# Performance work log

Measured on AMD Instinct MI355X. Metric: run time of the kernel, lower is better.

The kernel has to match this reference:

```python
import math
import jax, jax.numpy as jnp
from jax import lax
import numpy as np


D_MODEL = 2048
BATCH = 16
SEQ = 2048
DEPTH = 1

CHUNK = 64
EPS = 1e-6
SSM_WIDTH = D_MODEL // 4
SSM_GROUP = 16
SSM_GROUPS = SSM_WIDTH // SSM_GROUP
SSM_STATE = 64
MLSTM_WIDTH = D_MODEL - SSM_WIDTH
MLSTM_HEADS = 4
MLSTM_HEAD_DIM = MLSTM_WIDTH // MLSTM_HEADS
CONV_WIDTH = 4
PEER_HEADS = 8
PEER_QUERY_DIM = 256
PEER_NKEYS = 128
PEER_TOPK = 16
PEER_EXPERTS = PEER_NKEYS * PEER_NKEYS
PEER_TOKEN_BLOCK = 128
IN_SPLITS = (SSM_WIDTH, MLSTM_WIDTH, MLSTM_WIDTH, MLSTM_HEADS, MLSTM_HEADS, D_MODEL, D_MODEL)
IN_WIDTH = sum(IN_SPLITS)
IN_OFFSETS = tuple(int(o) for o in np.cumsum(IN_SPLITS)[:-1])


def rmsnorm(x, g):
    xf = x.astype(jnp.float32)
    y = xf * lax.rsqrt(jnp.mean(xf * xf, axis=-1, keepdims=True) + EPS)
    return (y * g.astype(jnp.float32)).astype(x.dtype)


def s5_branch(u, lam_re, lam_im, log_dt, b_re, b_im, c_re, c_im, d_skip, w_glu):
    bsz, seq, _ = u.shape
    f32 = jnp.float32
    uf = u.astype(f32).reshape(bsz, seq, SSM_GROUPS, SSM_GROUP)
    lam = lax.complex(lam_re.astype(f32), lam_im.astype(f32))
    dt = jnp.exp(log_dt.astype(f32))[:, None]
    a_bar = jnp.exp(lam * dt)
    b_bar = ((a_bar - 1.0) / lam)[..., None] * lax.complex(b_re.astype(f32), b_im.astype(f32))
    bu = jnp.einsum('gph,bsgh->bsgp', b_bar, uf.astype(jnp.complex64))
    a_full = jnp.broadcast_to(a_bar, bu.shape)

    def combine(left, right):
        a_l, b_l = left
        a_r, b_r = right
        return a_r * a_l, a_r * b_l + b_r

    _, states = lax.associative_scan(combine, (a_full, bu), axis=1)
    c = lax.complex(c_re.astype(f32), c_im.astype(f32))
    y = jnp.real(jnp.einsum('ghp,bsgp->bsgh', c, states)) + d_skip.astype(f32).reshape(SSM_GROUPS, SSM_GROUP) * uf
    y = jax.nn.gelu(y.reshape(bsz, seq, SSM_WIDTH)).astype(u.dtype)
    val, gate = jnp.split(y @ w_glu, 2, axis=-1)
    return val * jax.nn.sigmoid(gate)


def causal_conv(x, w, b):
    seq = x.shape[1]
    xp = jnp.pad(x, ((0, 0), (CONV_WIDTH - 1, 0), (0, 0)))
    out = b
    for j in range(CONV_WIDTH):
        out = out + xp[:, j:j + seq] * w[j]
    return out


def _to_chunks(t):
    b, s = t.shape[:2]
    t = t.reshape((b, s // CHUNK, CHUNK) + t.shape[2:])
    t = jnp.swapaxes(t, 2, 3)
    return jnp.moveaxis(t, 1, 0)


def mlstm_chunkwise(q, k, v, i_pre, logf):
    bsz, seq, nh, dk = q.shape
    dv = v.shape[-1]
    f32 = jnp.float32
    causal = jnp.tril(jnp.ones((CHUNK, CHUNK), dtype=bool))

    def step(carry, inp):
        c_prev, n_prev, m_prev = carry
        qc, kc, vc, ic, fc = inp
        bcum = jnp.cumsum(fc, axis=-1)
        log_w = bcum[..., :, None] - bcum[..., None, :] + ic[..., None, :]
        log_w = jnp.where(causal, log_w, -jnp.inf)
        log_inter = bcum + m_prev[..., None]
        m_t = jnp.maximum(log_inter, jnp.max(log_w, axis=-1))
        w = jnp.exp(log_w - m_t[..., None])
        inter = jnp.exp(log_inter - m_t)
        sw = jnp.einsum('bhtd,bhsd->bhts', qc, kc) * w
        num = jnp.einsum('bhts,bhse->bhte', sw, vc) + inter[..., None] * jnp.einsum('bhed,bhtd->bhte', c_prev, qc)
        den = jnp.sum(sw, axis=-1) + inter * jnp.einsum('bhd,bhtd->bht', n_prev, qc)
        h = num / jnp.maximum(jnp.abs(den), jnp.exp(-m_t))[..., None]
        b_last = bcum[..., -1]
        m_new = m_t[..., -1]
        w_end = jnp.exp(b_last[..., None] - bcum + ic - m_new[..., None])
        decay = jnp.exp(b_last + m_prev - m_new)
        c_new = decay[..., None, None] * c_prev + jnp.einsum('bhs,bhse,bhsd->bhed', w_end, vc, kc)
        n_new = decay[..., None] * n_prev + jnp.einsum('bhs,bhsd->bhd', w_end, kc)
        return (c_new, n_new, m_new), h

    init = (jnp.zeros((bsz, nh, dv, dk), f32), jnp.zeros((bsz, nh, dk), f32), jnp.zeros((bsz, nh), f32))
    xs = (_to_chunks(q), _to_chunks(k), _to_chunks(v), _to_chunks(i_pre), _to_chunks(logf))
    _, hs = lax.scan(step, init, xs)
    hs = jnp.swapaxes(jnp.moveaxis(hs, 0, 1), 2, 3)
    return hs.reshape(bsz, seq, nh, dv)


def mlstm_branch(xm, z, i_raw, f_raw, conv_w, conv_b, w_q, w_k, w_v, b_i, b_f, mh_gain, skip, w_proj):
    bsz, seq, _ = xm.shape
    f32 = jnp.float32
    heads = lambda t: t.reshape(bsz, seq, MLSTM_HEADS, MLSTM_HEAD_DIM)
    xc = jax.nn.silu(causal_conv(xm, conv_w, conv_b))
    q = jnp.einsum('bshd,hde->bshe', heads(xc), w_q).astype(f32)
    k = (jnp.einsum('bshd,hde->bshe', heads(xc), w_k) * MLSTM_HEAD_DIM ** -0.5).astype(f32)
    v = jnp.einsum('bshd,hde->bshe', heads(xm), w_v).astype(f32)
    i_pre = (i_raw + b_i).astype(f32)
    logf = jax.nn.log_sigmoid((f_raw + b_f).astype(f32))
    h = mlstm_chunkwise(q, k, v, i_pre, logf)
    h = jax.nn.sigmoid(heads(z).astype(f32)) * h
    mu = jnp.mean(h, axis=-1, keepdims=True)
    var = jnp.mean(jnp.square(h - mu), axis=-1, keepdims=True)
    h = ((h - mu) * lax.rsqrt(var + EPS)).reshape(bsz, seq, MLSTM_WIDTH)
    h = h * mh_gain.astype(f32) + skip.astype(f32) * xc.astype(f32)
    return h.astype(xm.dtype) @ w_proj


def peer(h, w_query, key1, key2, expert_u, expert_v):
    bsz, seq, d = h.shape
    n_tok = bsz * seq
    hk = PEER_HEADS * PEER_TOPK
    t = h.reshape(n_tok, d)
    qr = (t @ w_query).reshape(n_tok, PEER_HEADS, PEER_QUERY_DIM)
    q1, q2 = jnp.split(qr, 2, axis=-1)
    s1 = jnp.einsum('thd,hnd->thn', q1, key1).astype(jnp.float32)
    s2 = jnp.einsum('thd,hnd->thn', q2, key2).astype(jnp.float32)
    v1, i1 = lax.top_k(s1, PEER_TOPK)
    v2, i2 = lax.top_k(s2, PEER_TOPK)
    cand = (v1[..., :, None] + v2[..., None, :]).reshape(n_tok, PEER_HEADS, PEER_TOPK * PEER_TOPK)
    cand_idx = (i1[..., :, None] * PEER_NKEYS + i2[..., None, :]).reshape(n_tok, PEER_HEADS, PEER_TOPK * PEER_TOPK)
    top_s, pos = lax.top_k(cand, PEER_TOPK)
    experts = jnp.take_along_axis(cand_idx, pos, axis=-1)
    gates = jax.nn.softmax(top_s, axis=-1).astype(h.dtype)

    def block(args):
        tb, eb, gb = args
        u = jnp.take(expert_u, eb, axis=0)
        act = jax.nn.gelu(jnp.einsum('ted,td->te', u, tb)) * gb
        vv = jnp.take(expert_v, eb, axis=0)
        return jnp.einsum('te,ted->td', act, vv)

    nb = n_tok // PEER_TOKEN_BLOCK
    out = lax.map(block, (t.reshape(nb, PEER_TOKEN_BLOCK, d),
                          experts.reshape(nb, PEER_TOKEN_BLOCK, hk),
                          gates.reshape(nb, PEER_TOKEN_BLOCK, hk)))
    return out.reshape(bsz, seq, d)


def setup_inputs(seed: int = 0) -> dict:
    key = jax.random.key(seed)
    keys = jax.random.split(key, 40)
    cnt = [0]
    f32 = jnp.float32

    def nk():
        cnt[0] += 1
        return keys[cnt[0] - 1]

    def nrm(shape, scale):
        return jax.random.normal(nk(), shape, f32) * scale

    L = DEPTH
    G, P, H = SSM_GROUPS, SSM_STATE, SSM_GROUP
    hd = MLSTM_HEAD_DIM
    half = PEER_QUERY_DIM // 2
    return {
        'x': nrm((BATCH, SEQ, D_MODEL), 1.0),
        'norm1_g': 1.0 + nrm((L, D_MODEL), 0.02),
        'w_in': nrm((L, D_MODEL, IN_WIDTH), D_MODEL ** -0.5),
        'lam_re': -0.5 + nrm((L, G, P), 0.01),
        'lam_im': jnp.pi * jnp.arange(P, dtype=f32) + nrm((L, G, P), 0.01),
        'log_dt': jax.random.uniform(nk(), (L, G), f32, math.log(1e-3), math.log(1e-1)),
        'b_re': nrm((L, G, P, H), (2 * H) ** -0.5),
        'b_im': nrm((L, G, P, H), (2 * H) ** -0.5),
        'c_re': nrm((L, G, H, P), (2 * P) ** -0.5),
        'c_im': nrm((L, G, H, P), (2 * P) ** -0.5),
        'd_skip': nrm((L, SSM_WIDTH), 1.0),
        'w_glu': nrm((L, SSM_WIDTH, 2 * D_MODEL), SSM_WIDTH ** -0.5),
        'conv_w': nrm((L, CONV_WIDTH, MLSTM_WIDTH), 0.5),
        'conv_b': nrm((L, MLSTM_WIDTH), 0.02),
        'w_q': nrm((L, MLSTM_HEADS, hd, hd), hd ** -0.5),
        'w_k': nrm((L, MLSTM_HEADS, hd, hd), hd ** -0.5),
        'w_v': nrm((L, MLSTM_HEADS, hd, hd), hd ** -0.5),
        'b_i': nrm((L, MLSTM_HEADS), 0.1),
        'b_f': jnp.linspace(3.0, 6.0, MLSTM_HEADS, dtype=f32) + nrm((L, MLSTM_HEADS), 0.1),
        'mh_gain': 1.0 + nrm((L, MLSTM_WIDTH), 0.02),
        'mlstm_skip': 1.0 + nrm((L, MLSTM_WIDTH), 0.02),
        'w_mlstm_out': nrm((L, MLSTM_WIDTH, D_MODEL), MLSTM_WIDTH ** -0.5),
        'w_out': nrm((L, D_MODEL, D_MODEL), D_MODEL ** -0.5),
        'norm2_g': 1.0 + nrm((L, D_MODEL), 0.02),
        'w_query': nrm((L, D_MODEL, PEER_HEADS * PEER_QUERY_DIM), D_MODEL ** -0.5),
        'key1': nrm((L, PEER_HEADS, PEER_NKEYS, half), half ** -0.5),
        'key2': nrm((L, PEER_HEADS, PEER_NKEYS, half), half ** -0.5),
        'expert_u': nrm((L, PEER_EXPERTS, D_MODEL), D_MODEL ** -0.5),
        'expert_v': nrm((L, PEER_EXPERTS, D_MODEL), (PEER_HEADS * PEER_TOPK) ** -0.5),
        'norm_f_g': 1.0 + nrm((D_MODEL,), 0.02),
    }


def reference(x, norm1_g, w_in, lam_re, lam_im, log_dt, b_re, b_im, c_re, c_im, d_skip, w_glu,
              conv_w, conv_b, w_q, w_k, w_v, b_i, b_f, mh_gain, mlstm_skip, w_mlstm_out, w_out,
              norm2_g, w_query, key1, key2, expert_u, expert_v, norm_f_g):
    h = x
    for l in range(DEPTH):
        hn = rmsnorm(h, norm1_g[l])
        proj = hn @ w_in[l]
        u_ssm, xm, z, i_raw, f_raw, g_a, g_b = jnp.split(proj, IN_OFFSETS, axis=-1)
        y_a = s5_branch(u_ssm, lam_re[l], lam_im[l], log_dt[l], b_re[l], b_im[l],
                        c_re[l], c_im[l], d_skip[l], w_glu[l])
        y_b = mlstm_branch(xm, z, i_raw, f_raw, conv_w[l], conv_b[l], w_q[l], w_k[l], w_v[l],
                           b_i[l], b_f[l], mh_gain[l], mlstm_skip[l], w_mlstm_out[l])
        merged = jax.nn.sigmoid(g_a) * y_a + jax.nn.sigmoid(g_b) * y_b
        h = h + merged @ w_out[l]
        h = h + peer(rmsnorm(h, norm2_g[l]), w_query[l], key1[l], key2[l], expert_u[l], expert_v[l])
    return rmsnorm(h, norm_f_g)
```

## Files before the change

kernel.hip:

```cpp
#include <hip/hip_runtime.h>
#include <hip/hip_cooperative_groups.h>
#include <cstdio>
namespace cg = cooperative_groups;

#ifndef MULTI
#define MULTI 0
#endif
#ifndef PROBE13
#define PROBE13 0
#endif
#ifndef REPMASK
#define REPMASK 0
#endif

typedef unsigned short u16;
typedef __attribute__((ext_vector_type(8))) short bf16x8;
typedef __attribute__((ext_vector_type(4))) float f32x4;
typedef __attribute__((ext_vector_type(4))) unsigned u32x4;

constexpr int T = 32768, D = 2048;
constexpr int NT = 512, BK = 64, LROW = 72;
constexpr int GEMM_LDS = 2 * (256 + 128) * LROW * 2;
constexpr int LDS_BYTES = 151552;
constexpr int NPH = 18;

constexpr size_t MBy = 1u << 20;
constexpr size_t OFF_WIN = 0, OFF_WGLU = 31 * MBy, OFF_WQ = 35 * MBy, OFF_WK = 37 * MBy, OFF_WV = 39 * MBy,
                 OFF_WMO = 41 * MBy, OFF_WOUT = 47 * MBy, OFF_WQRY = 55 * MBy, OFF_KEY1 = 63 * MBy,
                 OFF_KEY2 = 63 * MBy + 512 * 1024, OFF_KMAT = 64 * MBy, OFF_EMAT = 65 * MBy, OFF_MMAT = 73 * MBy,
                 OFF_AL = 81 * MBy, OFF_GIF = 82 * MBy, OFF_GATES = 83 * MBy, OFF_V5 = 87 * MBy, OFF_X5 = 95 * MBy,
                 OFF_R1 = 100 * MBy, OFF_R2 = 228 * MBy, OFF_R3 = 324 * MBy, OFF_R6 = 420 * MBy, OFF_R7 = 452 * MBy,
                 OFF_R4 = 548 * MBy, OFF_R5 = 676 * MBy, OFF_R8 = 804 * MBy, OFF_R9 = 900 * MBy, OFF_R10 = 996 * MBy,
                 WS_END = 1012 * MBy;
constexpr size_t OFF_ESC = 81 * MBy + 128 * 1024;
constexpr size_t OFF_H1B = OFF_R2 + 64 * MBy;
constexpr size_t OFF_CTL = 81 * MBy + 512 * 1024;

struct KArgs { const float* in[30]; float* out; unsigned char* ws; int ph_lo, ph_hi; };

__device__ __forceinline__ u16 f2bf(float f) { unsigned u = __float_as_uint(f); u += 0x7fffu + ((u >> 16) & 1u); return (u16)(u >> 16); }
__device__ __forceinline__ float bf2f(u16 h) { return __uint_as_float(((unsigned)h) << 16); }
__device__ __forceinline__ float bflo(unsigned u) { return __uint_as_float(u << 16); }
__device__ __forceinline__ float bfhi(unsigned u) { return __uint_as_float(u & 0xffff0000u); }
__device__ __forceinline__ unsigned pack2(float a, float b) { return (unsigned)f2bf(a) | ((unsigned)f2bf(b) << 16); }
__device__ __forceinline__ float sigm(float x) { return 1.f / (1.f + __expf(-x)); }
__device__ __forceinline__ float gelu_t(float x) { return x * sigm(1.5957691216f * (x + 0.044715f * x * x * x)); }
__device__ __forceinline__ float wave_sum(float v) {
#pragma unroll
  for (int o = 32; o; o >>= 1) v += __shfl_xor(v, o);
  return v;
}
__device__ __forceinline__ unsigned wave_maxu(unsigned v) {
#pragma unroll
  for (int o = 32; o; o >>= 1) { unsigned t = (unsigned)__shfl_xor((int)v, o); v = t > v ? t : v; }
  return v;
}
__device__ __forceinline__ unsigned ordkey(float f) { unsigned u = __float_as_uint(f); return (u & 0x80000000u) ? ~u : (u | 0x80000000u); }


typedef __attribute__((ext_vector_type(2))) float f32x2;
__device__ __forceinline__ float wave_maxf(float v) {
#pragma unroll
  for (int o = 32; o; o >>= 1) v = fmaxf(v, __shfl_xor(v, o));
  return v;
}
__device__ __forceinline__ unsigned pk4_fp8(float4 f, float sc) {
  int w = 0;
  w = __builtin_amdgcn_cvt_pk_fp8_f32(f.x * sc, f.y * sc, w, false);
  w = __builtin_amdgcn_cvt_pk_fp8_f32(f.z * sc, f.w * sc, w, true);
  return (unsigned)w;
}
__device__ __forceinline__ void convert_fp8_rows(const float* __restrict__ src, unsigned char* __restrict__ dst, float* __restrict__ inv_scale, int nrows) {
  const int lane = threadIdx.x & 63; const int gw = blockIdx.x * 8 + (threadIdx.x >> 6); const int nw = gridDim.x * 8;
  for (int r = gw; r < nrows; r += nw) {
    const float4* p = (const float4*)(src + (size_t)r * 2048);
    float4 v[8]; float mx = 0.f;
#pragma unroll
    for (int i = 0; i < 2; ++i)
#pragma unroll
      for (int q = 0; q < 4; ++q) {
        { const f32x4 t4 = __builtin_nontemporal_load((const f32x4*)p + i * 256 + lane * 4 + q); v[i * 4 + q] = make_float4(t4[0], t4[1], t4[2], t4[3]); }
        mx = fmaxf(mx, fmaxf(fmaxf(fabsf(v[i * 4 + q].x), fabsf(v[i * 4 + q].y)), fmaxf(fabsf(v[i * 4 + q].z), fabsf(v[i * 4 + q].w))));
      }
    mx = wave_maxf(mx);
    const float sc = mx > 0.f ? 224.f / mx : 1.f;
    if (lane == 0) inv_scale[r] = 1.f / sc;
#pragma unroll
    for (int i = 0; i < 2; ++i) {
      uint4 o; o.x = pk4_fp8(v[i * 4 + 0], sc); o.y = pk4_fp8(v[i * 4 + 1], sc); o.z = pk4_fp8(v[i * 4 + 2], sc); o.w = pk4_fp8(v[i * 4 + 3], sc);
      *(uint4*)(dst + (size_t)(i * 8 + (lane >> 3)) * (16384 * 128) + (size_t)r * 128 + (lane & 7) * 16) = o;
    }
  }
}


#define XB_TMO      128
#define XB_XCNT(j)  (256  + 64 * (j))
#define XB_XSUB(j)  (1280 + 64 * (j))
#define XB_XGEN(j)  (2304 + 64 * (j))
#define XB_TOP      3328
#define XB_TOPGEN   3392
#define XCD_BAR_WORDS 3456
#define XB_SPIN_CAP (1u << 22)
#define LAS __attribute__((address_space(3)))
constexpr size_t OFF_BAR = 81 * MBy + 768 * 1024;
__device__ __forceinline__ unsigned xb_ld(unsigned* p)              { return __hip_atomic_load(p, __ATOMIC_RELAXED, __HIP_MEMORY_SCOPE_AGENT); }
__device__ __forceinline__ unsigned xb_add(unsigned* p, unsigned v) { return __hip_atomic_fetch_add(p, v, __ATOMIC_RELAXED, __HIP_MEMORY_SCOPE_AGENT); }
#define XB_SPIN(cond, bar) do { unsigned _sp = 0; while (cond) { __builtin_amdgcn_s_sleep(1); \
    if ((++_sp & 255u) == 0u) { if (xb_ld(&(bar)[XB_TMO])) break; if (_sp > XB_SPIN_CAP) { atomicAdd(&(bar)[XB_TMO], 1u); break; } } } } while (0)
struct XcdBarrier { unsigned* bar; unsigned x; volatile LAS unsigned* st; };
__device__ __forceinline__ XcdBarrier xcd_barrier_post(unsigned* bar, volatile LAS unsigned* st) {
  XcdBarrier b; b.bar = bar; b.x = (unsigned)__builtin_amdgcn_s_getreg((3 << 11) | 20) & 0xFu; b.st = st;
  if (threadIdx.x == 0) (void)xb_add(&bar[XB_XCNT(b.x)], 1u);
  return b;
}
__device__ __forceinline__ void xcd_barrier_complete(unsigned* bar, unsigned x, unsigned& nloc, unsigned& nx) {
  const unsigned G = gridDim.x * gridDim.y * gridDim.z;
  unsigned sum, cnt, mine, sp = 0u;
  for (;;) {
    sum = 0u; cnt = 0u; mine = 0u;
#pragma unroll
    for (unsigned j = 0; j < 16; ++j) { const unsigned c = xb_ld(&bar[XB_XCNT(j)]); sum += c; cnt += (c > 0u) ? 1u : 0u; mine = (j == x) ? c : mine; }
    if (sum == G) break;
    __builtin_amdgcn_s_sleep(1);
    if ((++sp & 255u) == 0u) { if (xb_ld(&bar[XB_TMO])) break; if (sp > XB_SPIN_CAP) { atomicAdd(&bar[XB_TMO], 1u); break; } }
  }
  nloc = mine > 0u ? mine : 1u; nx = cnt > 0u ? cnt : 1u;
}
__device__ __forceinline__ void xcd_barrier(const XcdBarrier& b) {
  asm volatile("s_waitcnt vmcnt(0)" ::: "memory");
  __syncthreads();
  if (threadIdx.x == 0) {
    unsigned* bar = b.bar;
    __builtin_amdgcn_s_waitcnt(0);
    unsigned nloc = b.st[0], nx = b.st[1];
    if (nloc == 0u) { xcd_barrier_complete(bar, b.x, nloc, nx); b.st[0] = nloc; b.st[1] = nx; }
    const unsigned old = xb_add(&bar[XB_XSUB(b.x)], 1u);
    const unsigned gen = old / nloc;
    if (old + 1u == (gen + 1u) * nloc) {
      __builtin_amdgcn_fence(__ATOMIC_RELEASE, "agent");
      asm volatile("s_waitcnt vmcnt(0)" ::: "memory");
      const unsigned og = xb_add(&bar[XB_TOP], 1u);
      const unsigned tg = og / nx;
      if (og + 1u == (tg + 1u) * nx) xb_add(&bar[XB_TOPGEN], 1u);
      else XB_SPIN(xb_ld(&bar[XB_TOPGEN]) == tg, bar);
      __builtin_amdgcn_fence(__ATOMIC_ACQUIRE, "agent");
      xb_add(&bar[XB_XGEN(b.x)], 1u);
      asm volatile("s_waitcnt vmcnt(0)" ::: "memory");
    } else {
      XB_SPIN(xb_ld(&bar[XB_XGEN(b.x)]) == gen, bar);
      __builtin_amdgcn_fence(__ATOMIC_ACQUIRE, "agent");
      asm volatile("s_waitcnt vmcnt(0)" ::: "memory");
    }
  }
  __syncthreads();
}

__device__ __forceinline__ unsigned xcc_id() { return (unsigned)__builtin_amdgcn_s_getreg((3 << 11) | 20) & 0xFu; }
__device__ __forceinline__ void census(const KArgs& a) {
  if (threadIdx.x == 0) {
    unsigned* ctl = (unsigned*)(a.ws + OFF_CTL);
    const unsigned x = xcc_id();
    const unsigned r = atomicAdd(&ctl[x], 1u);
    ctl[16 + blockIdx.x] = (x << 16) | r;
// ... 156 lines not shown
    const u16* sa = lds + st * (BM + BN) * LROW + (wm * (BM / WM) + l15) * LROW + quad * 8;
    const u16* sb = lds + st * (BM + BN) * LROW + BM * LROW + (wn * (BN / WN) + l15) * LROW + quad * 8;
#pragma unroll
    for (int kk = 0; kk < 2; ++kk) {
      bf16x8 fa[TM], fb[TN];
#pragma unroll
      for (int i = 0; i < TM; ++i) fa[i] = *(const bf16x8*)(sa + i * 16 * LROW + kk * 32);
#pragma unroll
      for (int j = 0; j < TN; ++j) fb[j] = *(const bf16x8*)(sb + j * 16 * LROW + kk * 32);
#pragma unroll
      for (int i = 0; i < TM; ++i)
#pragma unroll
        for (int j = 0; j < TN; ++j) acc[i][j] = SWAP ? __builtin_amdgcn_mfma_f32_16x16x32_bf16(fb[j], fa[i], acc[i][j], 0, 0, 0) : __builtin_amdgcn_mfma_f32_16x16x32_bf16(fa[i], fb[j], acc[i][j], 0, 0, 0);
    }
  };
  gload0(0);
  lstore0(0);
  __syncthreads();
#pragma unroll 1
  for (int kt = 0; kt < nk; ++kt) {
    const bool more = kt + 1 < nk;
    if (more) gload0((kt + 1) * BK);
    compute(kt & 1);
    if (more) lstore0((kt + 1) & 1);
    __syncthreads();
  }
}
template <int BM, int BN, int WM, int WN>
__device__ __forceinline__ void zero_acc(f32x4 (&acc)[BM / WM / 16][BN / WN / 16]) {
#pragma unroll
  for (int i = 0; i < BM / WM / 16; ++i)
#pragma unroll
    for (int j = 0; j < BN / WN / 16; ++j) acc[i][j] = (f32x4){0.f, 0.f, 0.f, 0.f};
}
template <int BM, int BN, int WM, int WN, class EF>
__device__ __forceinline__ void epilogue(f32x4 (&acc)[BM / WM / 16][BN / WN / 16], int m0, int n0, EF ef) {
  const int lane = threadIdx.x & 63, wave = threadIdx.x >> 6;
  const int wm = wave % WM, wn = wave / WM;
  const int l15 = lane & 15, quad = lane >> 4;
#pragma unroll
  for (int i = 0; i < BM / WM / 16; ++i)
#pragma unroll
    for (int j = 0; j < BN / WN / 16; ++j) ef(m0 + wm * (BM / WM) + i * 16 + quad * 4, n0 + wn * (BN / WN) + j * 16 + l15, acc[i][j]);
}

template <int BM, int BN, int WM, int WN, class EF>
__device__ __forceinline__ void epilogue_t(f32x4 (&acc)[BM / WM / 16][BN / WN / 16], int m0, int n0, EF ef) {
  const int lane = threadIdx.x & 63, wave = threadIdx.x >> 6;
  const int wm = wave % WM, wn = wave / WM;
  const int l15 = lane & 15, quad = lane >> 4;
#pragma unroll
  for (int i = 0; i < BM / WM / 16; ++i)
#pragma unroll
    for (int j = 0; j < BN / WN / 16; ++j) ef(m0 + wm * (BM / WM) + i * 16 + l15, n0 + wn * (BN / WN) + j * 16 + quad * 4, acc[i][j]);
}
__device__ __forceinline__ uint2 pack4(f32x4 v) { uint2 o; o.x = pack2(v[0], v[1]); o.y = pack2(v[2], v[3]); return o; }

template <class CM>
__device__ __forceinline__ void tconv(const float* __restrict__ src, int src_ld, int K, int N, u16* __restrict__ dst, float scale, CM colmap, float* tile) {
  const int tk = K / 64, tn = N / 64;
  for (int t = blockIdx.x; t < tk * tn; t += gridDim.x) {
    const int k0 = (t % tk) * 64, n0 = (t / tk) * 64;
#pragma unroll
    for (int i = 0; i < 8; ++i) {
      int idx = threadIdx.x + i * NT; int kk = idx >> 6, nn = idx & 63; int sc = colmap(n0 + nn);
      tile[kk * 65 + nn] = sc >= 0 ? src[(size_t)(k0 + kk) * src_ld + sc] * scale : 0.f;
    }
    __syncthreads();
#pragma unroll
    for (int i = 0; i < 8; ++i) {
      int idx = threadIdx.x + i * NT; int nn = idx >> 6, kk = idx & 63;
      dst[(size_t)(n0 + nn) * K + k0 + kk] = f2bf(tile[kk * 65 + nn]);
    }
    __syncthreads();
  }
}

__device__ __forceinline__ void rmsnorm_rows(const float* __restrict__ src, const float* __restrict__ g, u16* __restrict__ dst) {
  const int lane = threadIdx.x & 63; const int gw = blockIdx.x * 8 + (threadIdx.x >> 6); const int nw = gridDim.x * 8;
  for (int r = gw; r < T; r += nw) {
    const float4* p = (const float4*)(src + (size_t)r * D);
    float4 v[8]; float ss = 0.f;
#pragma unroll
    for (int i = 0; i < 8; ++i) { const f32x4 t4 = __builtin_nontemporal_load((const f32x4*)p + lane + i * 64); v[i] = make_float4(t4[0], t4[1], t4[2], t4[3]); ss += v[i].x * v[i].x + v[i].y * v[i].y + v[i].z * v[i].z + v[i].w * v[i].w; }
    ss = wave_sum(ss);
    const float rs = rsqrtf(ss * (1.f / D) + 1e-6f);
#pragma unroll
    for (int i = 0; i < 8; ++i) {
      float4 gg = ((const float4*)g)[lane + i * 64];
      uint2 o; o.x = pack2(v[i].x * rs * gg.x, v[i].y * rs * gg.y); o.y = pack2(v[i].z * rs * gg.z, v[i].w * rs * gg.w);
      ((uint2*)(dst + (size_t)r * D))[lane + i * 64] = o;
    }
  }
}

__device__ __forceinline__ void convert_flat(const float* __restrict__ src, u16* __restrict__ dst, size_t n8) {
  for (size_t i = (size_t)blockIdx.x * NT + threadIdx.x; i < n8; i += (size_t)gridDim.x * NT) {
    float4 a = ((const float4*)src)[2 * i], b = ((const float4*)src)[2 * i + 1];
    uint4 o; o.x = pack2(a.x, a.y); o.y = pack2(a.z, a.w); o.z = pack2(b.x, b.y); o.w = pack2(b.z, b.w);
    ((uint4*)dst)[i] = o;
  }
}

__device__ void s5_build(const KArgs& a, float* sm) {
  float* aT = sm; float* aT1 = sm + 128; float* coef = sm + 256; float* Bb = sm + 384;
  const float* lam_re = a.in[3]; const float* lam_im = a.in[4]; const float* log_dt = a.in[5];
  const float* b_re = a.in[6]; const float* b_im = a.in[7]; const float* c_re = a.in[8]; const float* c_im = a.in[9];
  u16* Kmat = (u16*)(a.ws + OFF_KMAT); u16* Emat = (u16*)(a.ws + OFF_EMAT); u16* Mmat = (u16*)(a.ws + OFF_MMAT);
  float* aL = (float*)(a.ws + OFF_AL);
  const int tid = threadIdx.x;
  for (int item = blockIdx.x; item < 32 * 64; item += gridDim.x) {
    const int g = item >> 6, tau = item & 63;
    if (tid < 64) {
      const int p = tid;
      const float lr = lam_re[g * 64 + p], li = lam_im[g * 64 + p], dt = expf(log_dt[g]);
      const double wr = (double)lr * (double)dt, wi = (double)li * (double)dt;
      const double twopi = 6.283185307179586476925;
      auto cpow = [&](int n, float& re, float& im) {
        double th = wi * n; th -= twopi * rint(th / twopi);
        float mag = expf((float)(wr * n)); float s, c; s = sinf((float)th); c = cosf((float)th);
        re = mag * c; im = mag * s;
      };
      float ar, ai; cpow(1, ar, ai);
      float nr = ar - 1.f, ni = ai; float inv = 1.f / (lr * lr + li * li);
      coef[2 * p] = (nr * lr + ni * li) * inv; coef[2 * p + 1] = (ni * lr - nr * li) * inv;
      float r0, i0, r1, i1; cpow(tau, r0, i0); cpow(tau + 1, r1, i1);
      aT[2 * p] = r0; aT[2 * p + 1] = i0; aT1[2 * p] = r1; aT1[2 * p + 1] = i1;
      if (tau == 63) { aL[(g * 64 + p) * 2] = r1; aL[(g * 64 + p) * 2 + 1] = i1; }
    }
    __syncthreads();
    for (int idx = tid; idx < 1024; idx += NT) {
      const int p = idx >> 4;
      const float br = b_re[g * 1024 + idx], bi = b_im[g * 1024 + idx];
      const float cr = coef[2 * p], ci = coef[2 * p + 1];
      Bb[2 * idx] = cr * br - ci * bi; Bb[2 * idx + 1] = cr * bi + ci * br;
    }
    __syncthreads();
    if (tid < 256) {
      const int h = tid >> 4, h2 = tid & 15; float s = 0.f;
      for (int p = 0; p < 64; ++p) {
        const float cr = c_re[g * 1024 + h * 64 + p], ci = c_im[g * 1024 + h * 64 + p];
        const float car = cr * aT[2 * p] - ci * aT[2 * p + 1], cai = cr * aT[2 * p + 1] + ci * aT[2 * p];
        s += car * Bb[2 * (p * 16 + h2)] - cai * Bb[2 * (p * 16 + h2) + 1];
      }
      Kmat[((size_t)(g * 64 + tau) * 16 + h) * 16 + h2] = f2bf(s);
    }
    for (int idx = tid; idx < 1024; idx += NT) {
      {
        const int h = idx >> 6, p = idx & 63;
        const float cr = c_re[g * 1024 + idx], ci = c_im[g * 1024 + idx];
        const float car = cr * aT1[2 * p] - ci * aT1[2 * p + 1], cai = cr * aT1[2 * p + 1] + ci * aT1[2 * p];
        const size_t base = ((size_t)g * 1024 + tau * 16 + h) * 128;
        Emat[base + p] = f2bf(car); Emat[base + 64 + p] = f2bf(-cai);
      }
      {
        const int p = idx >> 4, h2 = idx & 15; const int s = 63 - tau;
        const float br = Bb[2 * idx], bi = Bb[2 * idx + 1];
        const float mr = aT[2 * p] * br - aT[2 * p + 1] * bi, mi = aT[2 * p] * bi + aT[2 * p + 1] * br;
        Mmat[((size_t)g * 128 + p) * 1024 + s * 16 + h2] = f2bf(mr);
        Mmat[((size_t)g * 128 + 64 + p) * 1024 + s * 16 + h2] = f2bf(mi);
      }
    }
    __syncthreads();
  }
}

__device__ __forceinline__ void phase0(const KArgs& a, unsigned char* ldsb) {
// ... 557 lines not shown
  unsigned* buf = (unsigned*)ldsb + wave * (64 * 33);
  const int lr = lane >> 3, lc = lane & 7;
  for (int task = gw; task < T * 8 / 64; task += nw) {
    const size_t item0 = (size_t)task * 64;
    unsigned a1[16], a2[16];
#pragma unroll
    for (int j = 0; j < 16; ++j) { a1[j] = 0u; a2[j] = 0u; }
    auto build = [&](unsigned (&arr)[16], const int w) {
#pragma unroll 1
      for (int ch = 0; ch < 4; ++ch) {
        f32x4 v[8];
#pragma unroll
        for (int p = 0; p < 8; ++p) v[p] = *(const f32x4*)(sc + (item0 + lr + 8 * p) * 256 + w * 128 + ch * 32 + lc * 4);
#pragma unroll
        for (int p = 0; p < 8; ++p) {
          unsigned* d = buf + (lr + 8 * p) * 33 + lc * 4;
          d[0] = __float_as_uint(v[p][0]); d[1] = __float_as_uint(v[p][1]); d[2] = __float_as_uint(v[p][2]); d[3] = __float_as_uint(v[p][3]);
        }
#pragma unroll
        for (int e = 0; e < 32; ++e) {
          const float x = __uint_as_float(buf[lane * 33 + e]);
          ins16(arr, (ordkey(x) & ~127u) | (unsigned)(127 - (ch * 32 + e)));
        }
      }
    };
    build(a1, 0);
    build(a2, 1);
    unsigned* kb = buf + lane * 33;
#pragma unroll
    for (int j = 0; j < 16; ++j) { kb[j] = a1[j]; kb[16 + j] = a2[j]; }
    float v2[16];
#pragma unroll
    for (int j = 0; j < 16; ++j) v2[j] = keyval(a2[j], 127u);
    unsigned c[16];
#pragma unroll
    for (int j = 0; j < 16; ++j) c[j] = 0u;
#pragma unroll 1
    for (int ai = 0; ai < 16; ++ai) {
      const float va = keyval(kb[ai], 127u);
#pragma unroll
      for (int bi = 0; bi < 16; ++bi) ins16(c, (ordkey(va + v2[bi]) & ~255u) | (unsigned)(255 - (ai * 16 + bi)));
    }
    const float mx = keyval(c[0], 255u);
    float ev[16]; float es = 0.f; unsigned ex[16];
#pragma unroll
    for (int j = 0; j < 16; ++j) {
      ev[j] = __expf(keyval(c[j], 255u) - mx); es += ev[j];
      const int ci = 255 - (int)(c[j] & 255u);
      const unsigned k1 = kb[ci >> 4], k2 = kb[16 + (ci & 15)];
      ex[j] = (127u - (k1 & 127u)) * 128u + (127u - (k2 & 127u));
    }
    const float inv = 1.f / es;
    const size_t ob = (item0 + lane) * 16;
    uint4 o0, o1;
    o0.x = ex[0] | (ex[1] << 16); o0.y = ex[2] | (ex[3] << 16); o0.z = ex[4] | (ex[5] << 16); o0.w = ex[6] | (ex[7] << 16);
    o1.x = ex[8] | (ex[9] << 16); o1.y = ex[10] | (ex[11] << 16); o1.z = ex[12] | (ex[13] << 16); o1.w = ex[14] | (ex[15] << 16);
    *(uint4*)(eidx + ob) = o0; *(uint4*)(eidx + ob + 8) = o1;
#pragma unroll
    for (int q = 0; q < 4; ++q) *(float4*)(gates + ob + q * 4) = make_float4(ev[q * 4] * inv, ev[q * 4 + 1] * inv, ev[q * 4 + 2] * inv, ev[q * 4 + 3] * inv);
  }
}

__device__ __forceinline__ void flush_rows(const float* stg, u16* dstbase, size_t rowlen, int tok0, int tstride, int nslot, int coloff) {
  const int lane = threadIdx.x & 63;
#pragma unroll
  for (int k = 0; k < 8; ++k) {
    const int idx = k * 64 + lane; const int slot = idx >> 5, off = idx & 31;
    if (slot < nslot) {
      const float4 v = ((const float4*)stg)[idx];
      uint2 o; o.x = pack2(v.x, v.y); o.y = pack2(v.z, v.w);
      *(uint2*)(dstbase + (size_t)(tok0 + slot * tstride) * rowlen + coloff + off * 4) = o;
    }
  }
}

__device__ __forceinline__ void phase13(const KArgs& a, unsigned char* ldsb, const int emask = 0xffff) {
  const int lane = threadIdx.x & 63, wave = threadIdx.x >> 6, l15 = lane & 15, quad = lane >> 4;
  const int lr = lane >> 3, lc = lane & 7;
  const u16* eidx = (const u16*)(a.ws + OFF_EIDX); const unsigned char* Eu8 = a.ws + OFF_R2; const unsigned char* t8 = a.ws + OFF_T8;
  u16* partial = (u16*)(a.ws + OFF_R4);
  float* stg = (float*)ldsb + wave * 2048;
  unsigned char* tb = ldsb + 65536 + wave * 9216;
  const XInfo xinf = xinfo(a); const int lb = xinf.lb, nlb = xinf.nlb; const int tstride = nlb * 8;
  for (int sl = xinf.xi; sl < 16; sl += xinf.np) {
    const unsigned char* ubase = Eu8 + (size_t)sl * (16384 * 128) + lc * 16;
    const size_t coff = (size_t)sl * 128 + quad * 32;
    int tok = lb * 8 + wave;
    int e[16];
    {
      const int t0 = tok < T ? tok : T - 1;
#pragma unroll
      for (int i = 0; i < 16; ++i) e[i] = eidx[(size_t)t0 * 128 + i * 8 + lr] & emask;
    }
    int j = 0, tok0 = tok;
    for (; tok < T; tok += tstride) {
      uint4 rr[16];
#pragma unroll
      for (int i = 0; i < 16; ++i) rr[i] = *(const uint4*)(ubase + (size_t)e[i] * 128);
      const uint4* bp = (const uint4*)(t8 + (size_t)tok * 2048 + coff);
      const uint4 b0 = bp[0], b1 = bp[1];
      {
        const int ntok = tok + tstride < T ? tok + tstride : T - 1;
#pragma unroll
        for (int i = 0; i < 16; ++i) e[i] = eidx[(size_t)ntok * 128 + i * 8 + lr] & emask;
      }
      const long bk[4] = {(long)(((unsigned long)b0.y << 32) | b0.x), (long)(((unsigned long)b0.w << 32) | b0.z),
                          (long)(((unsigned long)b1.y << 32) | b1.x), (long)(((unsigned long)b1.w << 32) | b1.z)};
#pragma unroll
      for (int half = 0; half < 2; ++half) {
#pragma unroll
        for (int i = 0; i < 8; ++i) *(uint4*)(tb + (i * 8 + lr) * 144 + lc * 16) = rr[half * 8 + i];
#pragma unroll
        for (int g4 = 0; g4 < 4; ++g4) {
          const uint4* ap = (const uint4*)(tb + (g4 * 16 + l15) * 144 + quad * 32);
          const uint4 a0 = ap[0], a1 = ap[1];
          const long ak[4] = {(long)(((unsigned long)a0.y << 32) | a0.x), (long)(((unsigned long)a0.w << 32) | a0.z),
                              (long)(((unsigned long)a1.y << 32) | a1.x), (long)(((unsigned long)a1.w << 32) | a1.z)};
          f32x4 acc = (f32x4){0.f, 0.f, 0.f, 0.f};
#pragma unroll
          for (int ks = 0; ks < 4; ++ks) acc = __builtin_amdgcn_mfma_f32_16x16x32_fp8_fp8(ak[ks], bk[ks], acc, 0, 0, 0);
          if (l15 == 0) *(float4*)(stg + j * 128 + (half * 4 + g4) * 16 + quad * 4) = make_float4(acc[0], acc[1], acc[2], acc[3]);
        }
      }
      if (++j == 16) { flush_rows(stg, partial + (size_t)sl * T * 128, 128, tok0, tstride, 16, 0); j = 0; tok0 = tok + tstride; }
    }
    if (j) flush_rows(stg, partial + (size_t)sl * T * 128, 128, tok0, tstride, j, 0);
  }
}

__device__ __forceinline__ void phase14(const KArgs& a) {
  const u16* partial = (const u16*)(a.ws + OFF_R4); const u16* eidx = (const u16*)(a.ws + OFF_EIDX);
  const float* gates = (const float*)(a.ws + OFF_GATE); float* act = (float*)(a.ws + OFF_ACT);
  const float* esc = (const float*)(a.ws + OFF_ESC); const float* tsc = (const float*)(a.ws + OFF_TSC);
  for (size_t i = (size_t)blockIdx.x * NT + threadIdx.x; i < (size_t)T * 128; i += (size_t)gridDim.x * NT) {
    float s = 0.f;
#pragma unroll
    for (int sl = 0; sl < 16; ++sl) s += bf2f(partial[(size_t)sl * T * 128 + i]);
    const int e = eidx[i]; const int tok = (int)(i >> 7);
    const float d = s * esc[e] * tsc[tok];
    act[i] = gelu_t(d) * gates[i] * esc[16384 + e];
  }
}

__device__ __forceinline__ void phase15(const KArgs& a, unsigned char* ldsb) {
  const int lane = threadIdx.x & 63, wave = threadIdx.x >> 6, c16 = lane & 15, esub = lane >> 4;
  const u16* eidx = (const u16*)(a.ws + OFF_EIDX); const float* act = (const float*)(a.ws + OFF_ACT);
  const unsigned char* Ev8 = a.ws + OFF_R2 + 32 * MBy; u16* po = (u16*)(a.ws + OFF_R5);
  uint2* ent = (uint2*)ldsb + wave * 128;
  float* stg = (float*)(ldsb + 8192) + wave * 2048;
  const XInfo xinf = xinfo(a); const int lb = xinf.lb, nlb = xinf.nlb; const int tstride = nlb * 8;
  for (int sl = xinf.xi; sl < 16; sl += xinf.np) {
    const unsigned char* vbase = Ev8 + (size_t)sl * (16384 * 128) + c16 * 8;
    int j = 0, tok0 = lb * 8 + wave;
    for (int tok = lb * 8 + wave; tok < T; tok += tstride) {
      {
        const unsigned ee = *(const unsigned*)(eidx + (size_t)tok * 128 + lane * 2);
        const float2 aa = *(const float2*)(act + (size_t)tok * 128 + lane * 2);
        uint4 w; w.x = (ee & 0xffffu) * 128u; w.y = __float_as_uint(aa.x); w.z = (ee >> 16) * 128u; w.w = __float_as_uint(aa.y);
        *(uint4*)(ent + lane * 2) = w;
      }
      asm volatile("" ::: "memory");
      uint2 vv[32]; float av[32];
#pragma unroll
      for (int i = 0; i < 32; ++i) {
        const uint2 en = ent[i * 4 + esub];
        vv[i] = *(const uint2*)(vbase + en.x); av[i] = __uint_as_float(en.y);
      }
      f32x2 o2[4];
#pragma unroll
      for (int k = 0; k < 4; ++k) o2[k] = (f32x2){0.f, 0.f};
#pragma unroll
      for (int i = 0; i < 32; ++i) {
        const f32x2 p0 = __builtin_amdgcn_cvt_pk_f32_fp8((int)vv[i].x, false), p1 = __builtin_amdgcn_cvt_pk_f32_fp8((int)vv[i].x, true);
        const f32x2 p2 = __builtin_amdgcn_cvt_pk_f32_fp8((int)vv[i].y, false), p3 = __builtin_amdgcn_cvt_pk_f32_fp8((int)vv[i].y, true);
        const f32x2 a2 = (f32x2){av[i], av[i]};
        o2[0] = __builtin_elementwise_fma(a2, p0, o2[0]); o2[1] = __builtin_elementwise_fma(a2, p1, o2[1]);
        o2[2] = __builtin_elementwise_fma(a2, p2, o2[2]); o2[3] = __builtin_elementwise_fma(a2, p3, o2[3]);
      }
      float o[8] = {o2[0][0], o2[0][1], o2[1][0], o2[1][1], o2[2][0], o2[2][1], o2[3][0], o2[3][1]};
#pragma unroll
      for (int k = 0; k < 8; ++k) { o[k] += __shfl_xor(o[k], 16); o[k] += __shfl_xor(o[k], 32); }
      if (esub == 0) {
        float4* dst = (float4*)(stg + j * 128 + c16 * 8);
        dst[0] = make_float4(o[0], o[1], o[2], o[3]); dst[1] = make_float4(o[4], o[5], o[6], o[7]);
      }
      asm volatile("" ::: "memory");
      if (++j == 16) { flush_rows(stg, po, 2048, tok0, tstride, 16, sl * 128); j = 0; tok0 = tok + tstride; }
    }
    if (j) flush_rows(stg, po, 2048, tok0, tstride, j, sl * 128);
  }
}

__device__ __forceinline__ void phase16(const KArgs& a) {
  const int lane = threadIdx.x & 63; const int gw = blockIdx.x * 8 + (threadIdx.x >> 6); const int nw = gridDim.x * 8;
  const u16* po = (const u16*)(a.ws + OFF_R5); const float* g = a.in[29]; float* out = a.out;
  for (int r = gw; r < T; r += nw) {
    const uint2* p = (const uint2*)((const u16*)(a.ws + OFF_H1B) + (size_t)r * D); const uint2* q = (const uint2*)(po + (size_t)r * D);
    float4 v[8]; float ss = 0.f;
#pragma unroll
    for (int i = 0; i < 8; ++i) {
      const uint2 x = p[lane + i * 64]; const uint2 y = q[lane + i * 64];
      v[i] = make_float4(bflo(x.x) + bflo(y.x), bfhi(x.x) + bfhi(y.x), bflo(x.y) + bflo(y.y), bfhi(x.y) + bfhi(y.y));
      ss += v[i].x * v[i].x + v[i].y * v[i].y + v[i].z * v[i].z + v[i].w * v[i].w;
    }
    ss = wave_sum(ss);
    const float rs = rsqrtf(ss * (1.f / D) + 1e-6f);
#pragma unroll
    for (int i = 0; i < 8; ++i) {
      const float4 gg = ((const float4*)g)[lane + i * 64];
      const f32x4 o4 = (f32x4){v[i].x * rs * gg.x, v[i].y * rs * gg.y, v[i].z * rs * gg.z, v[i].w * rs * gg.w};
      __builtin_nontemporal_store(o4, (f32x4*)(out + (size_t)r * D) + lane + i * 64);
    }
  }
}

__global__ void __launch_bounds__(NT) mega(KArgs a) {
  extern __shared__ __attribute__((aligned(16))) unsigned char ldsb[];
  u16* lds = (u16*)ldsb;
  cg::grid_group grid = cg::this_grid();
  const int lo = a.ph_lo, hi = a.ph_hi;
  volatile LAS unsigned* bst = (volatile LAS unsigned*)(LAS unsigned char*)(ldsb + LDS_BYTES - 16);
  if (threadIdx.x < 2) bst[threadIdx.x] = 0u;
  __syncthreads();
  XcdBarrier xbar; xbar.bar = (unsigned*)(a.ws + OFF_BAR); xbar.x = 0; xbar.st = bst;
#define GSYNC(k) do { if ((k) == 0) { grid.sync(); xbar = xcd_barrier_post((unsigned*)(a.ws + OFF_BAR), bst); } else xcd_barrier(xbar); } while (0)
#define PH(k, call) if (lo <= (k) && (k) < hi) { call; if ((k) + 1 < hi) GSYNC(k); }
  PH(0, phase0(a, ldsb))
  if (lo <= 1 && 1 < hi) census(a);
  PH(1, phase1(a, lds))
  PH(2, phase2(a, lds))
  PH(3, phase3(a, lds))
  PH(4, phase4(a, lds))
  PH(5, phase5(a, lds))
  PH(6, phase6(a))
  PH(7, phase7a(a, lds))
  PH(8, phase7b(a, lds))
  PH(9, phase8(a, lds))
  PH(10, phase9(a))
  PH(11, phase10(a, lds))
  PH(12, phase11(a, lds))
  PH(13, phase12(a, ldsb))
  PH(14, phase13(a, ldsb))
  PH(15, phase14(a))
  PH(16, phase15(a, ldsb))
  PH(17, phase16(a))
#undef PH
}

extern "C" void kernel_launch(void* const* d_in, const int* in_sizes, int n_in, void* d_out, int out_size, void* d_ws, size_t ws_size,
                              hipStream_t stream) {
  static int grid_blocks = 0;
  if (!grid_blocks) {
    if (ws_size < WS_END) { fprintf(stderr, "kernel_launch: workspace too small: %zu < %zu\n", ws_size, (size_t)WS_END); grid_blocks = -1; return; }
    int dev = 0, cus = 0, per_cu = 0;
    hipGetDevice(&dev);
    hipDeviceGetAttribute(&cus, hipDeviceAttributeMultiprocessorCount, dev);
    if (hipFuncSetAttribute((const void*)mega, hipFuncAttributeMaxDynamicSharedMemorySize, LDS_BYTES) != hipSuccess)
      fprintf(stderr, "kernel_launch: hipFuncSetAttribute failed\n");
    hipOccupancyMaxActiveBlocksPerMultiprocessor(&per_cu, (const void*)mega, NT, LDS_BYTES);
    if (per_cu < 1) { fprintf(stderr, "kernel_launch: occupancy query says %d blocks per CU\n", per_cu); per_cu = 1; }
    if (per_cu > 1) per_cu = 1;
    grid_blocks = cus * per_cu;
  }
  if (grid_blocks < 0) return;
  KArgs a{};
  for (int i = 0; i < 30; ++i) a.in[i] = (const float*)d_in[i];
  a.out = (float*)d_out; a.ws = (unsigned char*)d_ws;
#if MULTI
  for (int ph = 0; ph < NPH; ++ph) {
    a.ph_lo = ph; a.ph_hi = ph + 1;
    hipLaunchKernelGGL(mega, dim3(grid_blocks), dim3(NT), LDS_BYTES, stream, a);
  }
#else
  a.ph_lo = 0; a.ph_hi = NPH;
  void* args[] = {&a};
  hipError_t e = hipLaunchCooperativeKernel((const void*)mega, dim3(grid_blocks), dim3(NT), args, LDS_BYTES, stream);
  if (e != hipSuccess) fprintf(stderr, "cooperative launch failed: %s (grid %d)\n", hipGetErrorString(e), grid_blocks);
#endif
}
```

Baseline: 5.734 ms.

## Accumulate PEER key-score slices in registers and drop nontemporal hints

In phase13, the loop over the 16 query slices now sits inside the token loop, and each wave keeps the partial scores in register accumulators. Only one partial buffer per slice-group (np of them, not 16) is written to memory. phase14 then sums only the np partial buffers that were produced. This cuts partial-score writes and reads, at the cost of more accumulator registers. Separately, nontemporal loads and stores in the fp8 conversion, rmsnorm and final-norm paths are reverted to ordinary vector accesses.

Result: no change. 5.709 ms (-0.4%).

```diff
diff --git a/kernel.hip b/kernel.hip
--- a/kernel.hip
+++ b/kernel.hip
@@ -79,7 +79,7 @@
     for (int i = 0; i < 2; ++i)
 #pragma unroll
       for (int q = 0; q < 4; ++q) {
-        { const f32x4 t4 = __builtin_nontemporal_load((const f32x4*)p + i * 256 + lane * 4 + q); v[i * 4 + q] = make_float4(t4[0], t4[1], t4[2], t4[3]); }
+        v[i * 4 + q] = p[i * 256 + lane * 4 + q];
         mx = fmaxf(mx, fmaxf(fmaxf(fabsf(v[i * 4 + q].x), fabsf(v[i * 4 + q].y)), fmaxf(fabsf(v[i * 4 + q].z), fabsf(v[i * 4 + q].w))));
       }
     mx = wave_maxf(mx);
@@ -402,7 +402,7 @@
     const float4* p = (const float4*)(src + (size_t)r * D);
     float4 v[8]; float ss = 0.f;
 #pragma unroll
-    for (int i = 0; i < 8; ++i) { const f32x4 t4 = __builtin_nontemporal_load((const f32x4*)p + lane + i * 64); v[i] = make_float4(t4[0], t4[1], t4[2], t4[3]); ss += v[i].x * v[i].x + v[i].y * v[i].y + v[i].z * v[i].z + v[i].w * v[i].w; }
+    for (int i = 0; i < 8; ++i) { v[i] = p[lane + i * 64]; ss += v[i].x * v[i].x + v[i].y * v[i].y + v[i].z * v[i].z + v[i].w * v[i].w; }
     ss = wave_sum(ss);
     const float rs = rsqrtf(ss * (1.f / D) + 1e-6f);
 #pragma unroll
@@ -1126,9 +1126,7 @@
   float* stg = (float*)ldsb + wave * 2048;
   unsigned char* tb = ldsb + 65536 + wave * 9216;
   const XInfo xinf = xinfo(a); const int lb = xinf.lb, nlb = xinf.nlb; const int tstride = nlb * 8;
-  for (int sl = xinf.xi; sl < 16; sl += xinf.np) {
-    const unsigned char* ubase = Eu8 + (size_t)sl * (16384 * 128) + lc * 16;
-    const size_t coff = (size_t)sl * 128 + quad * 32;
+  {
     int tok = lb * 8 + wave;
     int e[16];
     {
@@ -1138,37 +1136,49 @@
     }
     int j = 0, tok0 = tok;
     for (; tok < T; tok += tstride) {
-      uint4 rr[16];
-#pragma unroll
-      for (int i = 0; i < 16; ++i) rr[i] = *(const uint4*)(ubase + (size_t)e[i] * 128);
-      const uint4* bp = (const uint4*)(t8 + (size_t)tok * 2048 + coff);
-      const uint4 b0 = bp[0], b1 = bp[1];
+      f32x4 accs[2][4];
+#pragma unroll
+      for (int hh = 0; hh < 2; ++hh)
+#pragma unroll
+        for (int g4 = 0; g4 < 4; ++g4) accs[hh][g4] = (f32x4){0.f, 0.f, 0.f, 0.f};
+      for (int sl = xinf.xi; sl < 16; sl += xinf.np) {
+        const unsigned char* ubase = Eu8 + (size_t)sl * (16384 * 128) + lc * 16;
+        u32x4 rr[16];
+#pragma unroll
+        for (int i = 0; i < 16; ++i) rr[i] = *(const u32x4*)(ubase + (size_t)e[i] * 128);
+        const u32x4* bp = (const u32x4*)(t8 + (size_t)tok * 2048 + (size_t)sl * 128 + quad * 32);
+        const u32x4 b0 = bp[0], b1 = bp[1];
+        const long bk[4] = {(long)(((unsigned long)b0[1] << 32) | b0[0]), (long)(((unsigned long)b0[3] << 32) | b0[2]),
+                            (long)(((unsigned long)b1[1] << 32) | b1[0]), (long)(((unsigned long)b1[3] << 32) | b1[2])};
+#pragma unroll
+        for (int half = 0; half < 2; ++half) {
+#pragma unroll
+          for (int i = 0; i < 8; ++i) *(u32x4*)(tb + (i * 8 + lr) * 144 + lc * 16) = rr[half * 8 + i];
+#pragma unroll
+          for (int g4 = 0; g4 < 4; ++g4) {
+            const u32x4* ap = (const u32x4*)(tb + (g4 * 16 + l15) * 144 + quad * 32);
+            const u32x4 a0 = ap[0], a1 = ap[1];
+            const long ak[4] = {(long)(((unsigned long)a0[1] << 32) | a0[0]), (long)(((unsigned long)a0[3] << 32) | a0[2]),
+                                (long)(((unsigned long)a1[1] << 32) | a1[0]), (long)(((unsigned long)a1[3] << 32) | a1[2])};
+#pragma unroll
+            for (int ks = 0; ks < 4; ++ks) accs[half][g4] = __builtin_amdgcn_mfma_f32_16x16x32_fp8_fp8(ak[ks], bk[ks], accs[half][g4], 0, 0, 0);
+          }
+        }
+      }
       {
         const int ntok = tok + tstride < T ? tok + tstride : T - 1;
 #pragma unroll
         for (int i = 0; i < 16; ++i) e[i] = eidx[(size_t)ntok * 128 + i * 8 + lr] & emask;
       }
-      const long bk[4] = {(long)(((unsigned long)b0.y << 32) | b0.x), (long)(((unsigned long)b0.w << 32) | b0.z),
-                          (long)(((unsigned long)b1.y << 32) | b1.x), (long)(((unsigned long)b1.w << 32) | b1.z)};
-#pragma unroll
-      for (int half = 0; half < 2; ++half) {
-#pragma unroll
-        for (int i = 0; i < 8; ++i) *(uint4*)(tb + (i * 8 + lr) * 144 + lc * 16) = rr[half * 8 + i];
-#pragma unroll
-        for (int g4 = 0; g4 < 4; ++g4) {
-          const uint4* ap = (const uint4*)(tb + (g4 * 16 + l15) * 144 + quad * 32);
-          const uint4 a0 = ap[0], a1 = ap[1];
-          const long ak[4] = {(long)(((unsigned long)a0.y << 32) | a0.x), (long)(((unsigned long)a0.w << 32) | a0.z),
-                              (long)(((unsigned long)a1.y << 32) | a1.x), (long)(((unsigned long)a1.w << 32) | a1.z)};
-          f32x4 acc = (f32x4){0.f, 0.f, 0.f, 0.f};
-#pragma unroll
-          for (int ks = 0; ks < 4; ++ks) acc = __builtin_amdgcn_mfma_f32_16x16x32_fp8_fp8(ak[ks], bk[ks], acc, 0, 0, 0);
-          if (l15 == 0) *(float4*)(stg + j * 128 + (half * 4 + g4) * 16 + quad * 4) = make_float4(acc[0], acc[1], acc[2], acc[3]);
-        }
-      }
-      if (++j == 16) { flush_rows(stg, partial + (size_t)sl * T * 128, 128, tok0, tstride, 16, 0); j = 0; tok0 = tok + tstride; }
-    }
-    if (j) flush_rows(stg, partial + (size_t)sl * T * 128, 128, tok0, tstride, j, 0);
+      if (l15 == 0) {
+#pragma unroll
+        for (int hh = 0; hh < 2; ++hh)
+#pragma unroll
+          for (int g4 = 0; g4 < 4; ++g4) *(f32x4*)(stg + j * 128 + (hh * 4 + g4) * 16 + quad * 4) = accs[hh][g4];
+      }
+      if (++j == 16) { flush_rows(stg, partial + (size_t)xinf.xi * T * 128, 128, tok0, tstride, 16, 0); j = 0; tok0 = tok + tstride; }
+    }
+    if (j) flush_rows(stg, partial + (size_t)xinf.xi * T * 128, 128, tok0, tstride, j, 0);
   }
 }
 
@@ -1176,10 +1186,11 @@
   const u16* partial = (const u16*)(a.ws + OFF_R4); const u16* eidx = (const u16*)(a.ws + OFF_EIDX);
   const float* gates = (const float*)(a.ws + OFF_GATE); float* act = (float*)(a.ws + OFF_ACT);
   const float* esc = (const float*)(a.ws + OFF_ESC); const float* tsc = (const float*)(a.ws + OFF_TSC);
+  const int npx = xinfo(a).np;
   for (size_t i = (size_t)blockIdx.x * NT + threadIdx.x; i < (size_t)T * 128; i += (size_t)gridDim.x * NT) {
     float s = 0.f;
 #pragma unroll
-    for (int sl = 0; sl < 16; ++sl) s += bf2f(partial[(size_t)sl * T * 128 + i]);
+    for (int sl = 0; sl < 16; ++sl) if (sl < npx) s += bf2f(partial[(size_t)sl * T * 128 + i]);
     const int e = eidx[i]; const int tok = (int)(i >> 7);
     const float d = s * esc[e] * tsc[tok];
     act[i] = gelu_t(d) * gates[i] * esc[16384 + e];
@@ -1252,8 +1263,7 @@
 #pragma unroll
     for (int i = 0; i < 8; ++i) {
       const float4 gg = ((const float4*)g)[lane + i * 64];
-      const f32x4 o4 = (f32x4){v[i].x * rs * gg.x, v[i].y * rs * gg.y, v[i].z * rs * gg.z, v[i].w * rs * gg.w};
-      __builtin_nontemporal_store(o4, (f32x4*)(out + (size_t)r * D) + lane + i * 64);
+      ((float4*)(out + (size_t)r * D))[lane + i * 64] = make_float4(v[i].x * rs * gg.x, v[i].y * rs * gg.y, v[i].z * rs * gg.z, v[i].w * rs * gg.w);
     }
   }
 }
```
